# Kernel tuning notes

Hardware: AMD Instinct MI355X
Metric: run time of the kernel (lower is better)

## Reference

```python
"""Two-layer hybrid autoregressive decoder trunk with post-LN DeepNorm residuals.
Layer 0 (even): one combined input projection feeds two parallel head groups:
  A = multi-scale causal mean pooling (PoolFormer style, windows 2/4/8/16, pool(x) - x)
  B = multi-scale retention (RetNet, chunkwise recurrent form, rotary relative phase)
  whose outputs are concatenated into one output projection; then a PEER channel mixer.
Layer 1 (odd): HGRN2 gated linear recurrence with state expansion (chunkwise form),
  then a PEER channel mixer.
Each sub-layer: h <- LayerNorm(alpha * h + sublayer(h)).
Input x: (BATCH, SEQ, D_MODEL) float32. Output: (BATCH, SEQ, D_MODEL).
"""
import jax
import jax.numpy as jnp
from jax import lax

D_MODEL = 1024
BATCH = 8
SEQ = 4096
DEPTH = 2

POOL_WINDOWS = (2, 4, 8, 16)
N_POOL_GROUPS = len(POOL_WINDOWS)
POOL_WIDTH = D_MODEL // 2
POOL_GROUP = POOL_WIDTH // N_POOL_GROUPS
RET_HEADS = 4
RET_QK_DIM = 64
RET_V_DIM = 128
RET_WIDTH = RET_HEADS * RET_V_DIM
RET_CHUNK = 128
ROPE_BASE = 10000.0
AB_SPLITS = (POOL_WIDTH,
             POOL_WIDTH + RET_HEADS * RET_QK_DIM,
             POOL_WIDTH + 2 * RET_HEADS * RET_QK_DIM,
             POOL_WIDTH + 2 * RET_HEADS * RET_QK_DIM + RET_WIDTH)
AB_IN = POOL_WIDTH + 2 * RET_HEADS * RET_QK_DIM + 2 * RET_WIDTH
AB_OUT_IN = POOL_WIDTH + RET_WIDTH
HGRN_HEADS = 8
HGRN_EXPAND = 128
HGRN_FDIM = HGRN_HEADS * HGRN_EXPAND
HGRN_V_DIM = D_MODEL // HGRN_HEADS
HGRN_CHUNK = 32
C_SPLITS = (HGRN_FDIM, 2 * HGRN_FDIM, 2 * HGRN_FDIM + D_MODEL)
C_IN = 2 * HGRN_FDIM + 2 * D_MODEL
PEER_HEADS = 8
PEER_NKEYS = 128
PEER_EXPERTS = PEER_NKEYS * PEER_NKEYS
PEER_KEY_DIM = 256
PEER_HALF = PEER_KEY_DIM // 2
PEER_TOPK = 16
PEER_BLOCK = 128
DN_ALPHA = (2 * DEPTH) ** 0.25
DN_BETA = (8 * DEPTH) ** -0.25
LN_EPS = 1e-5
N_EVEN = (DEPTH + 1) // 2
N_ODD = DEPTH // 2


def layer_norm(x, g, b):
    xf = x.astype(jnp.float32)
    mu = xf.mean(-1, keepdims=True)
    var = jnp.square(xf - mu).mean(-1, keepdims=True)
    return ((xf - mu) * lax.rsqrt(var + LN_EPS) * g + b).astype(x.dtype)


def head_layernorm(o, g):
    B_, S_, H, d = o.shape
    mu = o.mean(-1, keepdims=True)
    var = jnp.square(o - mu).mean(-1, keepdims=True)
    return ((o - mu) * lax.rsqrt(var + LN_EPS)).reshape(B_, S_, H * d) * g


def head_rmsnorm(o, g):
    B_, S_, H, d = o.shape
    y = o * lax.rsqrt(jnp.square(o).mean(-1, keepdims=True) + LN_EPS)
    return y.reshape(B_, S_, H * d) * g


def to_chunks(t, chunk, heads):
    B_, S_ = t.shape[0], t.shape[1]
    t = t.astype(jnp.float32).reshape(B_, S_ // chunk, chunk, heads, -1)
    return t.transpose(1, 0, 3, 2, 4)


def from_chunks(t):
    N, B_, H, C, d = t.shape
    return t.transpose(1, 0, 3, 2, 4).reshape(B_, N * C, H, d)


def pool_mixer(u, pool_w, pool_scale):
    B_, S_, _ = u.shape
    ug = u.astype(jnp.float32).reshape(B_, S_, N_POOL_GROUPS, POOL_GROUP)
    count = jnp.arange(1, S_ + 1, dtype=jnp.float32)
    outs = []
    for gi, w in enumerate(POOL_WINDOWS):
        xg = ug[:, :, gi]
        cs = jnp.cumsum(xg, axis=1)
        lagged = jnp.pad(cs, ((0, 0), (w, 0), (0, 0)))[:, :S_]
        mean = (cs - lagged) / jnp.minimum(count, float(w))[None, :, None]
        outs.append(mean - xg)
    p = jnp.stack(outs, axis=2).astype(u.dtype)
    y = jnp.einsum('bsgc,gcd->bsgd', p, pool_w).reshape(B_, S_, POOL_WIDTH)
    return y * pool_scale


def rotary(x, pos):
    half = x.shape[-1] // 2
    inv = 1.0 / (ROPE_BASE ** jnp.linspace(0.0, 1.0, half, dtype=jnp.float32))
    ang = pos[:, None] * inv[None, :]
    cos = jnp.cos(ang)[None, :, None, :]
    sin = jnp.sin(ang)[None, :, None, :]
    xf = x.astype(jnp.float32)
    x1, x2 = xf[..., :half], xf[..., half:]
    return jnp.concatenate([x1 * cos - x2 * sin, x2 * cos + x1 * sin], axis=-1)


def retention(q, k, v):
    C = RET_CHUNK
    H = q.shape[2]
    log_gamma = jnp.log1p(-jnp.exp2(-5.0 - jnp.arange(H, dtype=jnp.float32)))
    idx = jnp.arange(C, dtype=jnp.float32)
    diff = idx[:, None] - idx[None, :]
    dmask = jnp.where(diff >= 0, jnp.exp(log_gamma[:, None, None] * jnp.maximum(diff, 0.0)), 0.0)
    q_decay = jnp.exp(log_gamma[:, None] * (idx[None, :] + 1.0))[None, :, :, None]
    k_decay = jnp.exp(log_gamma[:, None] * (C - 1.0 - idx[None, :]))[None, :, :, None]
    chunk_decay = jnp.exp(log_gamma * C)[None, :, None, None]
    qc, kc, vc = to_chunks(q, C, H), to_chunks(k, C, H), to_chunks(v, C, H)
    scores = jnp.einsum('nbhcd,nbhsd->nbhcs', qc, kc) * dmask
    intra = jnp.einsum('nbhcs,nbhse->nbhce', scores, vc)

    def step(state, inp):
        q_n, k_n, v_n = inp
        cross = jnp.einsum('bhcd,bhde->bhce', q_n, state) * q_decay
        state = state * chunk_decay + jnp.einsum('bhsd,bhse->bhde', k_n * k_decay, v_n)
        return state, cross

    state0 = jnp.zeros((q.shape[0], H, q.shape[3], v.shape[3]), jnp.float32)
    _, cross = lax.scan(step, state0, (qc, kc, vc))
    return from_chunks(intra + cross)


def hgrn2_chunkwise(q, k, v, logf):
    C, H = HGRN_CHUNK, HGRN_HEADS
    qc, kc, vc, lc = (to_chunks(t, C, H) for t in (q, k, v, logf))
    b = jnp.cumsum(lc, axis=3)
    b_last = b[:, :, :, -1:, :]
    q_in = qc * jnp.exp(b)
    k_in = kc * jnp.exp(-b)
    k_out = kc * jnp.exp(b_last - b)
    causal = jnp.tril(jnp.ones((C, C), dtype=bool))
    scores = jnp.where(causal, jnp.einsum('nbhcd,nbhsd->nbhcs', q_in, k_in), 0.0)
    intra = jnp.einsum('nbhcs,nbhse->nbhce', scores, vc)
    chunk_decay = jnp.exp(b_last[:, :, :, 0, :])

    def step(state, inp):
        q_n, k_n, v_n, d_n = inp
        cross = jnp.einsum('bhcd,bhde->bhce', q_n, state)
        state = state * d_n[..., None] + jnp.einsum('bhsd,bhse->bhde', k_n, v_n)
        return state, cross

    state0 = jnp.zeros((q.shape[0], H, HGRN_EXPAND, HGRN_V_DIM), jnp.float32)
    _, cross = lax.scan(step, state0, (q_in, k_out, vc, chunk_decay))
    return from_chunks(intra + cross)


def mixer_ab(x, w_in, pool_w, pool_scale, ret_norm_g, w_out):
    B_, S_, _ = x.shape
    h = x @ w_in
    u, q, k, v, g = jnp.split(h, AB_SPLITS, axis=-1)
    y_a = pool_mixer(u, pool_w, pool_scale)
    pos = jnp.arange(S_, dtype=jnp.float32)
    q = rotary(q.reshape(B_, S_, RET_HEADS, RET_QK_DIM), pos)
    k = rotary(k.reshape(B_, S_, RET_HEADS, RET_QK_DIM), pos) * (RET_QK_DIM ** -0.5)
    o = retention(q, k, v.reshape(B_, S_, RET_HEADS, RET_V_DIM))
    y_b = head_layernorm(o, ret_norm_g) * jax.nn.silu(g.astype(jnp.float32))
    y = jnp.concatenate([y_a.astype(x.dtype), y_b.astype(x.dtype)], axis=-1)
    return y @ w_out


def mixer_c(x, w_in, lower_bound, norm_g, w_out):
    h = x @ w_in
    q, fz, i, g = jnp.split(h, C_SPLITS, axis=-1)
    f = lower_bound + (1.0 - lower_bound) * jax.nn.sigmoid(fz.astype(jnp.float32))
    o = hgrn2_chunkwise(q, 1.0 - f, i, jnp.log(f))
    y = head_rmsnorm(o, norm_g) * jax.nn.silu(g.astype(jnp.float32))
    return y.astype(x.dtype) @ w_out


def peer(x, w_q, sub_keys, u_tab, v_tab):
    B_, S_, D = x.shape
    xb = x.reshape((B_ * S_) // PEER_BLOCK, PEER_BLOCK, D)
    kk = PEER_TOPK * PEER_TOPK

    def block(xt):
        T = xt.shape[0]
        q = (xt @ w_q).reshape(T, PEER_HEADS, 2, PEER_HALF)
        s = jnp.einsum('thpd,hpkd->thpk', q, sub_keys).astype(jnp.float32)
        s_top, i_top = lax.top_k(s, PEER_TOPK)
        cand = (s_top[:, :, 0, :, None] + s_top[:, :, 1, None, :]).reshape(T, PEER_HEADS, kk)
        cand_id = (i_top[:, :, 0, :, None] * PEER_NKEYS + i_top[:, :, 1, None, :]).reshape(T, PEER_HEADS, kk)
        best, pos = lax.top_k(cand, PEER_TOPK)
        eid = jnp.take_along_axis(cand_id, pos, axis=-1)
        gate = jax.nn.softmax(best, axis=-1)
        u_sel = jnp.take(u_tab, eid, axis=0)
        v_sel = jnp.take(v_tab, eid, axis=0)
        act = jax.nn.gelu(jnp.einsum('td,thkd->thk', xt, u_sel).astype(jnp.float32), approximate=False)
        coef = (gate * act).astype(xt.dtype)
        return jnp.einsum('thk,thkd->td', coef, v_sel)

    return lax.map(block, xb).reshape(B_, S_, D)


def setup_inputs(seed: int = 0) -> dict:
    key = jax.random.key(seed)
    ks = jax.random.split(key, 16)

    def nrm(k, shape, scale):
        return jax.random.normal(k, shape, jnp.float32) * scale

    return {
        "x": nrm(ks[0], (BATCH, SEQ, D_MODEL), 1.0),
        "ab_w_in": nrm(ks[1], (N_EVEN, D_MODEL, AB_IN), D_MODEL ** -0.5),
        "pool_w": nrm(ks[2], (N_EVEN, N_POOL_GROUPS, POOL_GROUP, POOL_GROUP), POOL_GROUP ** -0.5),
        "pool_scale": 1.0 + nrm(ks[3], (N_EVEN, POOL_WIDTH), 0.02),
        "ret_norm_g": 1.0 + nrm(ks[4], (N_EVEN, RET_WIDTH), 0.02),
        "ab_w_out": nrm(ks[5], (N_EVEN, AB_OUT_IN, D_MODEL), AB_OUT_IN ** -0.5 * DN_BETA),
        "c_w_in": nrm(ks[6], (N_ODD, D_MODEL, C_IN), D_MODEL ** -0.5),
        "hgrn_lb": nrm(ks[7], (DEPTH, HGRN_FDIM), 0.1),
        "hgrn_norm_g": 1.0 + nrm(ks[8], (N_ODD, HGRN_HEADS * HGRN_V_DIM), 0.02),
        "c_w_out": nrm(ks[9], (N_ODD, D_MODEL, D_MODEL), D_MODEL ** -0.5 * DN_BETA),
        "peer_w_q": nrm(ks[10], (DEPTH, D_MODEL, PEER_HEADS * PEER_KEY_DIM), D_MODEL ** -0.5),
        "peer_sub_keys": nrm(ks[11], (DEPTH, PEER_HEADS, 2, PEER_NKEYS, PEER_HALF), PEER_HALF ** -0.5),
        "peer_u": nrm(ks[12], (DEPTH, PEER_EXPERTS, D_MODEL), D_MODEL ** -0.5),
        "peer_v": nrm(ks[13], (DEPTH, PEER_EXPERTS, D_MODEL), PEER_HEADS ** -0.5 * DN_BETA),
        "ln_g": 1.0 + nrm(ks[14], (DEPTH, 2, D_MODEL), 0.02),
        "ln_b": nrm(ks[15], (DEPTH, 2, D_MODEL), 0.02),
    }


def reference(x, ab_w_in, pool_w, pool_scale, ret_norm_g, ab_w_out, c_w_in, hgrn_lb,
              hgrn_norm_g, c_w_out, peer_w_q, peer_sub_keys, peer_u, peer_v, ln_g, ln_b):
    lb_p = jax.nn.softmax(hgrn_lb.astype(jnp.float32), axis=0)
    lower_bounds = jnp.cumsum(lb_p, axis=0) - lb_p[0]
    h = x
    for layer in range(DEPTH):
        j = layer // 2
        if layer % 2 == 0:
            mix = mixer_ab(h, ab_w_in[j], pool_w[j], pool_scale[j], ret_norm_g[j], ab_w_out[j])
        else:
            mix = mixer_c(h, c_w_in[j], lower_bounds[layer], hgrn_norm_g[j], c_w_out[j])
        h = layer_norm(DN_ALPHA * h + mix.astype(h.dtype), ln_g[layer, 0], ln_b[layer, 0])
        ffn = peer(h, peer_w_q[layer], peer_sub_keys[layer], peer_u[layer], peer_v[layer])
        h = layer_norm(DN_ALPHA * h + ffn.astype(h.dtype), ln_g[layer, 1], ln_b[layer, 1])
    return h
```

## Files before the change

### kernel.hip

```cpp
#include <hip/hip_runtime.h>
#include <cstdio>
#include <cstdint>

#ifndef MK_N_LAUNCHES
#define MK_N_LAUNCHES 1
#endif
#ifdef PROBE_L2
constexpr int NPHASE = 22;
#else
constexpr int NPHASE = 21;
#endif
#ifndef DUP_MASK
#define DUP_MASK 0u
#endif
constexpr int N_LAUNCHES = MK_N_LAUNCHES;

constexpr int BATCH = 8, SEQ = 4096, D = 1024, T = BATCH * SEQ;
constexpr int AB_IN = 2048, C_IN = 4096, NEXP = 16384;
constexpr float LN_EPS = 1e-5f;
constexpr float ALPHA = 1.41421356237309515f;
constexpr int NWAVES = 8, NTHR = 512;

constexpr size_t MiB = 1u << 20;
constexpr size_t WS_CTL = 0, CTL_ZERO_BYTES = 1 * MiB;
constexpr size_t WS_LB = 1 * MiB;
constexpr size_t WS_ROPE = 2 * MiB;
constexpr size_t WS_WABIN = 4 * MiB;
constexpr size_t WS_WABOUT = 8 * MiB;
constexpr size_t WS_WCIN = 10 * MiB;
constexpr size_t WS_WCOUT = 18 * MiB;
constexpr size_t WS_WQ = 20 * MiB;
constexpr size_t WS_KEYS = 28 * MiB;
constexpr size_t WS_DQU = 29 * MiB;
constexpr size_t WS_DQV = 29 * MiB + 131072;
constexpr size_t WS_U8 = 32 * MiB;
constexpr size_t WS_V8 = 64 * MiB;
constexpr size_t WS_POOLWT = 30 * MiB;
constexpr size_t WS_XB = 96 * MiB;
constexpr size_t WS_H0 = 160 * MiB;
constexpr size_t WS_LST = 288 * MiB;
constexpr size_t WS_Y = 320 * MiB;
constexpr size_t WS_H1 = 384 * MiB;
constexpr size_t WS_EID = 448 * MiB;
constexpr size_t WS_GATE = 464 * MiB;
constexpr size_t WS_CQ = 160 * MiB, WS_CK = 224 * MiB, WS_CV = 288 * MiB, WS_CG = 352 * MiB;
constexpr size_t WS_O = 416 * MiB;
constexpr size_t WS_Y2 = 160 * MiB;
constexpr size_t WS_Q1 = 224 * MiB;
constexpr size_t WS_DEC = 480 * MiB;
constexpr size_t WS_END = 484 * MiB;

constexpr int CW_BAR = 4096;
constexpr int LDS_BYTES = 147456;
constexpr int MISC_OFF = LDS_BYTES - 128;

#define GAS __attribute__((address_space(1)))
#define LAS __attribute__((address_space(3)))
typedef unsigned short bf16;
typedef unsigned v4u __attribute__((ext_vector_type(4)));
typedef unsigned v2u __attribute__((ext_vector_type(2)));
typedef float f32x4 __attribute__((ext_vector_type(4)));
typedef GAS unsigned gu32;
typedef short bf16x8 __attribute__((ext_vector_type(8)));
typedef int v8i __attribute__((ext_vector_type(8)));
typedef float f32x16 __attribute__((ext_vector_type(16)));
#define RLX_AGENT __ATOMIC_RELAXED, __HIP_MEMORY_SCOPE_AGENT
#define LDS_WAIT() asm volatile("s_waitcnt lgkmcnt(0)" ::: "memory")
__device__ __forceinline__ unsigned f2bf(float f) { unsigned u = __builtin_bit_cast(unsigned, f); return (u + 0x7fffu + ((u >> 16) & 1u)) >> 16; }
__device__ __forceinline__ unsigned pk2(float lo, float hi) { return f2bf(lo) | (f2bf(hi) << 16); }
__device__ __forceinline__ float bf2f(unsigned b) { return __builtin_bit_cast(float, b << 16); }
__device__ __forceinline__ float bflo(unsigned w) { return __builtin_bit_cast(float, w << 16); }
__device__ __forceinline__ float bfhi(unsigned w) { return __builtin_bit_cast(float, w & 0xffff0000u); }
__device__ __forceinline__ float wave_sum(float v) {
#pragma unroll
    for (int o = 1; o < 64; o <<= 1) v += __shfl_xor(v, o);
    return v;
}

#define XB_TMO      128
#define XB_XCNT(j)  (256  + 64 * (j))
#define XB_XSUB(j)  (1280 + 64 * (j))
#define XB_XGEN(j)  (2304 + 64 * (j))
#define XB_TOP      3328
#define XB_TOPGEN   3392
#define XCD_BAR_WORDS 3456
#define XB_SPIN_CAP (1u << 21)
__device__ __forceinline__ unsigned xb_ld(unsigned* p)              { return __hip_atomic_load(p, __ATOMIC_RELAXED, __HIP_MEMORY_SCOPE_AGENT); }
__device__ __forceinline__ unsigned xb_add(unsigned* p, unsigned v) { return __hip_atomic_fetch_add(p, v, __ATOMIC_RELAXED, __HIP_MEMORY_SCOPE_AGENT); }
__device__ __forceinline__ unsigned xb_xcc_id() { return (unsigned)__builtin_amdgcn_s_getreg((3 << 11) | 20) & 0xFu; }
#define XB_SPIN(cond, bar) do { unsigned _sp = 0; while (cond) { __builtin_amdgcn_s_sleep(1); \
    if ((++_sp & 255u) == 0u) { if (xb_ld(&(bar)[XB_TMO])) break; if (_sp > XB_SPIN_CAP) { atomicAdd(&(bar)[XB_TMO], 1u); break; } } } } while (0)
struct XcdBarrier { unsigned* bar; unsigned x; volatile LAS unsigned* st; };
__device__ __forceinline__ XcdBarrier xcd_barrier_post(unsigned* bar, volatile LAS unsigned* st) {
    XcdBarrier b; b.bar = bar; b.x = xb_xcc_id(); b.st = st;
    if (threadIdx.x == 0) (void)xb_add(&bar[XB_XCNT(b.x)], 1u);
    return b;
}
__device__ __forceinline__ void xcd_barrier_complete(unsigned* bar, unsigned x, unsigned& nloc, unsigned& nx) {
    const unsigned G = gridDim.x * gridDim.y * gridDim.z;
    unsigned sum, cnt, mine, sp = 0u;
    for (;;) {
        sum = 0u; cnt = 0u; mine = 0u;
#pragma unroll
        for (unsigned j = 0; j < 16; ++j) { const unsigned c = xb_ld(&bar[XB_XCNT(j)]); sum += c; cnt += (c > 0u) ? 1u : 0u; mine = (j == x) ? c : mine; }
        if (sum == G) break;
        __builtin_amdgcn_s_sleep(1);
        if ((++sp & 255u) == 0u) { if (xb_ld(&bar[XB_TMO])) break; if (sp > XB_SPIN_CAP) { atomicAdd(&bar[XB_TMO], 1u); break; } }
    }
    nloc = mine > 0u ? mine : 1u; nx = cnt > 0u ? cnt : 1u;
}
__device__ __forceinline__ void xcd_barrier(const XcdBarrier& b) {
    asm volatile("s_waitcnt vmcnt(0)" ::: "memory");
    __syncthreads();
    if (threadIdx.x == 0) {
        unsigned* bar = b.bar;
        __builtin_amdgcn_s_waitcnt(0);
        unsigned nloc = b.st[0], nx = b.st[1];
        if (nloc == 0u) { xcd_barrier_complete(bar, b.x, nloc, nx); b.st[0] = nloc; b.st[1] = nx; }
        const unsigned old = xb_add(&bar[XB_XSUB(b.x)], 1u);
        const unsigned gen = old / nloc;
        if (old + 1u == (gen + 1u) * nloc) {
            __builtin_amdgcn_fence(__ATOMIC_RELEASE, "agent");
            asm volatile("s_waitcnt vmcnt(0)" ::: "memory");
            const unsigned og = xb_add(&bar[XB_TOP], 1u);
            const unsigned tg = og / nx;
            if (og + 1u == (tg + 1u) * nx) xb_add(&bar[XB_TOPGEN], 1u);
            else XB_SPIN(xb_ld(&bar[XB_TOPGEN]) == tg, bar);
            __builtin_amdgcn_fence(__ATOMIC_ACQUIRE, "agent");
            xb_add(&bar[XB_XGEN(b.x)], 1u);
            asm volatile("s_waitcnt vmcnt(0)" ::: "memory");
        } else {
            XB_SPIN(xb_ld(&bar[XB_XGEN(b.x)]) == gen, bar);
            __builtin_amdgcn_fence(__ATOMIC_ACQUIRE, "agent");
            asm volatile("s_waitcnt vmcnt(0)" ::: "memory");
        }
    }
    __syncthreads();
}

__device__ __forceinline__ void p0_transpose_item(const float* W, int K, int N, bf16* WT, LAS float* scr, int item, int lane) {
    const int nblk = N / 32, kb = item / nblk, nb = item % nblk, k0 = 64 * kb, n0 = 32 * nb;
#pragma unroll 8
    for (int i = 0; i < 32; ++i) { const int kk = 2 * i + (lane >> 5); scr[kk * 33 + (lane & 31)] = W[(size_t)(k0 + kk) * N + n0 + (lane & 31)]; }
    LDS_WAIT(); asm volatile("" ::: "memory");
    const int c = lane & 7;
#pragma unroll
    for (int j = 0; j < 4; ++j) { const int n = (lane >> 3) + 8 * j; const LAS float* s = scr + (8 * c) * 33 + n;
        v4u o; o.x = pk2(s[0 * 33], s[1 * 33]); o.y = pk2(s[2 * 33], s[3 * 33]); o.z = pk2(s[4 * 33], s[5 * 33]); o.w = pk2(s[6 * 33], s[7 * 33]);
        *(GAS v4u*)(WT + (size_t)(n0 + n) * K + k0 + 8 * c) = o; }
    LDS_WAIT(); asm volatile("" ::: "memory");
}

template <class Epi>
__device__ __forceinline__ void gemm_naive(LAS unsigned char* lds, const bf16* A, const bf16* Bt, int M, int N, int K, const Epi& E) {
    LAS float* As = (LAS float*)lds;
    LAS float* Bs = As + 128 * 33;
    const int tid = threadIdx.x, tx = tid & 15, ty = tid >> 4;
    const int ntn = N / 128, ntiles = (M / 128) * ntn;
    for (int tile = blockIdx.x; tile < ntiles; tile += gridDim.x) {
        const int tm = tile / ntn, tn = tile % ntn;
        float acc[4][8];
#pragma unroll
        for (int i = 0; i < 4; ++i)
#pragma unroll
            for (int j = 0; j < 8; ++j) acc[i][j] = 0.f;
        for (int k0 = 0; k0 < K; k0 += 32) {
            { const int r = tid >> 2, kc = (tid & 3) * 8;
              const v4u va = *(const GAS v4u*)(A + (size_t)(tm * 128 + r) * K + k0 + kc);
              const v4u vb = *(const GAS v4u*)(Bt + (size_t)(tn * 128 + r) * K + k0 + kc);
              LAS float* pa = As + r * 33 + kc; LAS float* pb = Bs + r * 33 + kc;
              pa[0] = bflo(va.x); pa[1] = bfhi(va.x); pa[2] = bflo(va.y); pa[3] = bfhi(va.y); pa[4] = bflo(va.z); pa[5] = bfhi(va.z); pa[6] = bflo(va.w); pa[7] = bfhi(va.w);
              pb[0] = bflo(vb.x); pb[1] = bfhi(vb.x); pb[2] = bflo(vb.y); pb[3] = bfhi(vb.y); pb[4] = bflo(vb.z); pb[5] = bfhi(vb.z); pb[6] = bflo(vb.w); pb[7] = bfhi(vb.w); }
            __syncthreads();
#pragma unroll 8
            for (int kk = 0; kk < 32; ++kk) {
                float a[4], b[8];
#pragma unroll
                for (int i = 0; i < 4; ++i) a[i] = As[(ty * 4 + i) * 33 + kk];
#pragma unroll
                for (int j = 0; j < 8; ++j) b[j] = Bs[(tx + 16 * j) * 33 + kk];
#pragma unroll
                for (int i = 0; i < 4; ++i)
#pragma unroll
                    for (int j = 0; j < 8; ++j) acc[i][j] += a[i] * b[j];
            }
            __syncthreads();
        }
#pragma unroll
        for (int i = 0; i < 4; ++i)
#pragma unroll
            for (int j = 0; j < 8; ++j) E(tm * 128 + ty * 4 + i, tn * 128 + tx + 16 * j, acc[i][j]);
    }
}
struct EpiStore { bf16* O; int ldc;
    __device__ __forceinline__ void operator()(int r, int c, float v) const { O[(size_t)r * ldc + c] = (bf16)f2bf(v); } };
struct EpiResid { const bf16* X; float* Z;
    __device__ __forceinline__ void operator()(int r, int c, float v) const { Z[(size_t)r * D + c] = ALPHA * bf2f(X[(size_t)r * D + c]) + v; } };
struct EpiCIn { bf16 *CQ, *CK, *CV, *CG; const float* lb;
    __device__ __forceinline__ void operator()(int r, int c, float v) const {
        const int seg = c >> 10, cc = c & 1023; const size_t o = (size_t)r * D + cc;
        if (seg == 0) CQ[o] = (bf16)f2bf(v);
        else if (seg == 1) { const float k = (1.f - lb[cc]) / (1.f + expf(v)); CK[o] = (bf16)f2bf(k); }
        else if (seg == 2) CV[o] = (bf16)f2bf(v);
        else CG[o] = (bf16)f2bf(v);
    } };

namespace pg8 {
#define PG8_LAS __attribute__((address_space(3)))
typedef unsigned short bf16_t;
typedef short bf16x8 __attribute__((ext_vector_type(8)));
typedef float f32x4 __attribute__((ext_vector_type(4)));
typedef unsigned u32x4 __attribute__((ext_vector_type(4)));
constexpr int BM = 256, BK = 64, HALF = 128, HTB = HALF * BK * 2  , STAGE_BYTES = 8 * HTB, NXCD = 8, WGM = 8;

__host__ __device__ __forceinline__ int lds_byte(int r, int c) { const int st = (r >> 4) * 2 + (c >> 5), rr = r & 15, cc = c & 31, ob = rr * 64 + cc * 2; return st * 1024 + (ob ^ (((ob >> 9) & 1) << 5)); }
__host__ __device__ __forceinline__ void stage_rc(int b, int& R, int& C) { const int st = b / 1024, sb = b % 1024, swz = sb ^ (((sb >> 9) & 1) << 5); R = (st >> 1) * 16 + swz / 64; C = (st & 1) * 32 + (swz % 64) / 2; }
__host__ __device__ __forceinline__ int perm32(int rho) { const int n = rho >> 4, i = rho & 15; return 8 * (i >> 2) + 4 * n + (i & 3); }

struct Unit { int pm, pn; };
struct Gemm { const bf16_t* A; const bf16_t* Bt; int M, N, K; };

struct StaticOrder {
// ... 964 lines not shown
#pragma unroll
    for (int i = 0; i < 16; ++i) GROW(wB, i, V8, e0, 16 + i);
    for (;;) {
        const int tn = t + NGW; const bool has_next = tn < T;
        v2u nxr[4]; int ne0 = e0, ne1 = e1; float nc0 = 0.f, nc1 = 0.f;
        if (has_next) {
#pragma unroll
            for (int j = 0; j < 4; ++j) nxr[j] = *((const GAS v2u*)(X + (size_t)tn * D) + lane + 64 * j);
            ne0 = EID[(size_t)tn * 128 + lane] & EMASK; ne1 = EID[(size_t)tn * 128 + 64 + lane] & EMASK; nc0 = COEF[(size_t)tn * 128 + lane]; nc1 = COEF[(size_t)tn * 128 + 64 + lane];
        }
        f32x2 acc[8];
#pragma unroll
        for (int j = 0; j < 8; ++j) acc[j] = (f32x2){0.f, 0.f};
#define VBATCH(w, CREG, BASE, NEREG, NBASE) { const int cr_ = __builtin_bit_cast(int, (CREG)); \
            _Pragma("unroll") for (int i = 0; i < 16; ++i) { const float cf = __builtin_bit_cast(float, __builtin_amdgcn_readlane(cr_, (BASE) + i)); const f32x2 c2 = (f32x2){cf, cf}; \
                acc[0] = FMA2(c2, CVT4(w[i].x, 0), acc[0]); acc[1] = FMA2(c2, CVT4(w[i].x, 1), acc[1]); \
                acc[2] = FMA2(c2, CVT4(w[i].x, 2), acc[2]); acc[3] = FMA2(c2, CVT4(w[i].x, 3), acc[3]); \
                acc[4] = FMA2(c2, CVT4(w[i].y, 0), acc[4]); acc[5] = FMA2(c2, CVT4(w[i].y, 1), acc[5]); \
                acc[6] = FMA2(c2, CVT4(w[i].y, 2), acc[6]); acc[7] = FMA2(c2, CVT4(w[i].y, 3), acc[7]); \
                GROW(w, i, V8, NEREG, (NBASE) + i); if ((i & 3) == 3) __builtin_amdgcn_sched_barrier(0); } }
        VBATCH(wA, c0, 0, e0, 32) VBATCH(wB, c0, 16, e0, 48) VBATCH(wA, c0, 32, e1, 0) VBATCH(wB, c0, 48, e1, 16)
        VBATCH(wA, c1, 0, e1, 32) VBATCH(wB, c1, 16, e1, 48) VBATCH(wA, c1, 32, ne0, 0) VBATCH(wB, c1, 48, ne0, 16)
#undef VBATCH
        float sm = 0.f;
#pragma unroll
        for (int j = 0; j < 4; ++j) { acc[2 * j] = (f32x2){bflo(xr[j].x), bfhi(xr[j].x)} * ALPHA + acc[2 * j]; acc[2 * j + 1] = (f32x2){bflo(xr[j].y), bfhi(xr[j].y)} * ALPHA + acc[2 * j + 1];
            sm += (acc[2 * j].x + acc[2 * j].y) + (acc[2 * j + 1].x + acc[2 * j + 1].y); }
        const float mean = wave_sum(sm) * (1.f / D); float s2 = 0.f;
#pragma unroll
        for (int j = 0; j < 8; ++j) { acc[j] = acc[j] - mean; s2 += acc[j].x * acc[j].x + acc[j].y * acc[j].y; }
        const float rstd = 1.f / sqrtf(wave_sum(s2) * (1.f / D) + LN_EPS);
#pragma unroll
        for (int j = 0; j < 4; ++j) { const f32x4 gg = *((const GAS f32x4*)g + lane + 64 * j), b4 = *((const GAS f32x4*)bb + lane + 64 * j);
            const f32x4 o = (f32x4){acc[2 * j].x, acc[2 * j].y, acc[2 * j + 1].x, acc[2 * j + 1].y} * rstd * gg + b4;
            if (FINAL) *((GAS f32x4*)(Of + (size_t)t * D) + lane + 64 * j) = o;
            else { v2u wo; wo.x = pk2(o.x, o.y); wo.y = pk2(o.z, o.w); *((GAS v2u*)(Ob + (size_t)t * D) + lane + 64 * j) = wo; } }
        if (!has_next) break;
        t = tn; e0 = ne0; e1 = ne1; c0 = nc0; c1 = nc1;
#pragma unroll
        for (int j = 0; j < 4; ++j) xr[j] = nxr[j];
    }
    }
}


template <bool FINAL>
__device__ __forceinline__ void phase_gather_v_mfma(const bf16* X, const int* EID, const float* COEF, const unsigned char* V4, const float* g, const float* bb, bf16* Ob, float* Of) {
    const int tid = threadIdx.x, lane = tid & 63, wave = tid >> 6;
    const int gw = blockIdx.x * NWAVES + wave, NGW = gridDim.x * NWAVES;
    const int n = lane & 31, hh = lane >> 5;
    unsigned mask[4];
#pragma unroll
    for (int d = 0; d < 4; ++d) mask[d] = (hh == (n >> 4) && d == ((n & 15) >> 2)) ? (0xFFu << (8 * (n & 3))) : 0u;
    float gl[16], bl[16];
#pragma unroll
    for (int r = 0; r < 16; ++r) { const int col = 32 * ((r & 3) + 8 * (r >> 2) + 4 * hh) + n; gl[r] = g[col]; bl[r] = bb[col]; }
    const unsigned laneoff = 16u * (unsigned)n;
    int t = gw;
    if (t < T) {
    int e0 = EID[(size_t)t * 128 + lane], e1 = EID[(size_t)t * 128 + 64 + lane];
    float c0 = COEF[(size_t)t * 128 + lane], c1 = COEF[(size_t)t * 128 + 64 + lane];
    v4u ring[16];
#define VLOADA(slot, ereg, lsel) { const int el_ = __shfl((ereg), (lsel) + hh); ring[slot] = *(const GAS v4u*)(V4 + (((unsigned)el_ << 9) + laneoff)); }
#pragma unroll
    for (int j = 0; j < 16; ++j) VLOADA(j, e0, 2 * j)
    for (;;) {
        const int tn = t + NGW; const bool has_next = tn < T;
        int ne0 = e0, ne1 = e1; float nc0 = 0.f, nc1 = 0.f;
        if (has_next) { ne0 = EID[(size_t)tn * 128 + lane]; ne1 = EID[(size_t)tn * 128 + 64 + lane]; nc0 = COEF[(size_t)tn * 128 + lane]; nc1 = COEF[(size_t)tn * 128 + 64 + lane]; }
        unsigned short xs[16];
#pragma unroll
        for (int r = 0; r < 16; ++r) xs[r] = X[(size_t)t * D + 32 * ((r & 3) + 8 * (r >> 2) + 4 * hh) + n];
        float cm = fmaxf(fabsf(c0), fabsf(c1));
#pragma unroll
        for (int o = 1; o < 64; o <<= 1) cm = fmaxf(cm, __shfl_xor(cm, o));
        unsigned ex = (__float_as_uint(cm) >> 23) & 0xffu; ex = ex < 8u ? 8u : ex;
        const float S = __uint_as_float((261u - ex) << 23), invS = __uint_as_float((ex - 7u) << 23);
        const unsigned wq = (unsigned)__builtin_amdgcn_cvt_pk_fp8_f32(c0 * S, c1 * S, 0, false);
        const int rep0 = (int)((wq & 0xffu) * 0x01010101u), rep1 = (int)(((wq >> 8) & 0xffu) * 0x01010101u);
        f32x16 acc;
#pragma unroll
        for (int r = 0; r < 16; ++r) acc[r] = 0.f;
#pragma unroll
        for (int J = 0; J < 64; ++J) {
            const int ra = __builtin_amdgcn_readlane((J >> 5) ? rep1 : rep0, (2 * J) & 63), rb = __builtin_amdgcn_readlane((J >> 5) ? rep1 : rep0, ((2 * J) & 63) + 1);
            v8i A, B;
            A[0] = (int)ring[J & 15].x; A[1] = (int)ring[J & 15].y; A[2] = (int)ring[J & 15].z; A[3] = (int)ring[J & 15].w; A[4] = 0; A[5] = 0; A[6] = 0; A[7] = 0;
#pragma unroll
            for (int d = 0; d < 4; ++d) { B[d] = ra & (int)mask[d]; B[4 + d] = rb & (int)mask[d]; }
            acc = __builtin_amdgcn_mfma_scale_f32_32x32x64_f8f6f4(A, B, acc, 4, 0, 0, 0x7f7f7f7f, 0, 0x7f7f7f7f);
            if (J + 16 < 64) { VLOADA(J & 15, ((J + 16) >> 5) ? e1 : e0, (2 * (J + 16)) & 63) }
            else { VLOADA(J & 15, ne0, 2 * (J + 16 - 64)) }
            if ((J & 3) == 3) __builtin_amdgcn_sched_barrier(0);
        }
        float z[16]; float sm = 0.f;
#pragma unroll
        for (int r = 0; r < 16; ++r) { const float av = acc[r]; z[r] = ALPHA * bf2f(xs[r]) + av * invS; sm += z[r]; }
        const float mean = wave_sum(sm) * (1.f / D); float s2 = 0.f;
#pragma unroll
        for (int r = 0; r < 16; ++r) { z[r] -= mean; s2 += z[r] * z[r]; }
        const float rstd = 1.f / sqrtf(wave_sum(s2) * (1.f / D) + LN_EPS);
#pragma unroll
        for (int r = 0; r < 16; ++r) { const int col = 32 * ((r & 3) + 8 * (r >> 2) + 4 * hh) + n; const float o = z[r] * rstd * gl[r] + bl[r];
            if (FINAL) Of[(size_t)t * D + col] = o; else Ob[(size_t)t * D + col] = (bf16)f2bf(o); }
        if (!has_next) break;
        t = tn; e0 = ne0; e1 = ne1; c0 = nc0; c1 = nc1;
    }
#undef VLOADA
    }
}
__device__ __forceinline__ void phase_hgrn_prep(unsigned char* ws, float* scratch  ) {
    const int tid = threadIdx.x, lane = tid & 63, wave = tid >> 6;
    const int gw = blockIdx.x * NWAVES + wave, NGW = gridDim.x * NWAVES;
    bf16* CQ = (bf16*)(ws + WS_CQ); bf16* CK = (bf16*)(ws + WS_CK); const bf16* CV = (const bf16*)(ws + WS_CV);
    bf16* KOT = (bf16*)scratch; bf16* VT = (bf16*)scratch + (size_t)T * D; float* DEC = (float*)(ws + WS_DEC);
    for (int item = gw; item < 1024 * 8; item += NGW) {
        const int g = item >> 3, h = item & 7; const size_t t0 = (size_t)g * 32;
        float k0[32], k1[32], b0[32], b1[32]; float c0 = 0.f, c1 = 0.f;
#pragma unroll
        for (int s2 = 0; s2 < 32; ++s2) { const size_t o = (t0 + s2) * D + h * 128 + 2 * lane;
            const unsigned kw = *(const GAS unsigned*)(CK + o), qw = *(const GAS unsigned*)(CQ + o);
            const float ka = bflo(kw), kb = bfhi(kw);
            c0 += __logf(1.f - ka); c1 += __logf(1.f - kb);
            k0[s2] = ka; k1[s2] = kb; b0[s2] = c0; b1[s2] = c1;
            *(GAS unsigned*)(CQ + o) = pk2(bflo(qw) * __expf(c0), bfhi(qw) * __expf(c1));
            *(GAS unsigned*)(CK + o) = pk2(ka * __expf(-c0), kb * __expf(-c1)); }
        { GAS v4u* r0 = (GAS v4u*)(KOT + ((size_t)g * 1024 + h * 128 + 2 * lane) * 32);
#pragma unroll
          for (int j = 0; j < 4; ++j) { v4u w;
              w.x = pk2(k0[8 * j + 0] * __expf(c0 - b0[8 * j + 0]), k0[8 * j + 1] * __expf(c0 - b0[8 * j + 1])); w.y = pk2(k0[8 * j + 2] * __expf(c0 - b0[8 * j + 2]), k0[8 * j + 3] * __expf(c0 - b0[8 * j + 3]));
              w.z = pk2(k0[8 * j + 4] * __expf(c0 - b0[8 * j + 4]), k0[8 * j + 5] * __expf(c0 - b0[8 * j + 5])); w.w = pk2(k0[8 * j + 6] * __expf(c0 - b0[8 * j + 6]), k0[8 * j + 7] * __expf(c0 - b0[8 * j + 7]));
              r0[j] = w; }
#pragma unroll
          for (int j = 0; j < 4; ++j) { v4u w;
              w.x = pk2(k1[8 * j + 0] * __expf(c1 - b1[8 * j + 0]), k1[8 * j + 1] * __expf(c1 - b1[8 * j + 1])); w.y = pk2(k1[8 * j + 2] * __expf(c1 - b1[8 * j + 2]), k1[8 * j + 3] * __expf(c1 - b1[8 * j + 3]));
              w.z = pk2(k1[8 * j + 4] * __expf(c1 - b1[8 * j + 4]), k1[8 * j + 5] * __expf(c1 - b1[8 * j + 5])); w.w = pk2(k1[8 * j + 6] * __expf(c1 - b1[8 * j + 6]), k1[8 * j + 7] * __expf(c1 - b1[8 * j + 7]));
              r0[4 + j] = w; } }
        *(GAS v2u*)(DEC + (size_t)g * 1024 + h * 128 + 2 * lane) = (v2u){__float_as_uint(__expf(c0)), __float_as_uint(__expf(c1))};
        { unsigned va[16], vb[16];
#pragma unroll
          for (int j = 0; j < 16; ++j) { const unsigned w0 = *(const GAS unsigned*)(CV + (t0 + 2 * j) * D + h * 128 + 2 * lane), w1 = *(const GAS unsigned*)(CV + (t0 + 2 * j + 1) * D + h * 128 + 2 * lane);
              va[j] = (w0 & 0xffffu) | (w1 << 16); vb[j] = (w0 >> 16) | (w1 & 0xffff0000u); }
          GAS v4u* r0 = (GAS v4u*)(VT + ((size_t)g * 1024 + h * 128 + 2 * lane) * 32);
#pragma unroll
          for (int j = 0; j < 4; ++j) { r0[j] = (v4u){va[4 * j], va[4 * j + 1], va[4 * j + 2], va[4 * j + 3]}; r0[4 + j] = (v4u){vb[4 * j], vb[4 * j + 1], vb[4 * j + 2], vb[4 * j + 3]}; } }
    }
}
__device__ __forceinline__ void phase_hgrn_scan(LAS unsigned char* lds, unsigned char* ws, const float* scratch) {
    const int tid = threadIdx.x, lane = tid & 63, wave = __builtin_amdgcn_readfirstlane(tid >> 6);
    const int c = lane & 31, hh = lane >> 5;
    const bf16* QI = (const bf16*)(ws + WS_CQ); const bf16* KI = (const bf16*)(ws + WS_CK);
    const bf16* KOT = (const bf16*)scratch; const bf16* VT = (const bf16*)scratch + (size_t)T * D; const float* DEC = (const float*)(ws + WS_DEC);
    bf16* O = (bf16*)(ws + WS_O);
    constexpr int BUF = 30720, O_KI = 0, O_QI = 8704, O_KOT = 17408, O_VT = 27648, O_DEC = 30208, O_ST = 61440, O_P = 70144;
    for (int item = blockIdx.x; item < 256; item += gridDim.x) {
        const int es = item & 3, h = (item >> 2) & 7, b = item >> 5;
        __syncthreads();
        for (int i = tid; i < 8704 / 16; i += NTHR) *(LAS v4u*)(lds + O_ST + i * 16) = (v4u){0u, 0u, 0u, 0u};
        f32x16 S[4];
#pragma unroll
        for (int blk = 0; blk < 4; ++blk)
#pragma unroll
            for (int r = 0; r < 16; ++r) S[blk][r] = 0.f;
        v4u rk, rq, ro, rx;
        auto load_chunk = [&](int n) {
            const size_t gch = (size_t)b * 128 + n, t0 = gch * 32;
            rk = *(const GAS v4u*)(KI + (t0 + (tid >> 4)) * D + h * 128 + 8 * (tid & 15));
            rq = *(const GAS v4u*)(QI + (t0 + (tid >> 4)) * D + h * 128 + 8 * (tid & 15));
            ro = *(const GAS v4u*)(KOT + (gch * 1024 + h * 128 + (tid >> 2)) * 32 + 8 * (tid & 3));
            if (tid < 128) rx = *(const GAS v4u*)(VT + (gch * 1024 + h * 128 + es * 32 + (tid >> 2)) * 32 + 8 * (tid & 3));
            else if (tid < 160) rx = *(const GAS v4u*)(DEC + gch * 1024 + h * 128 + 4 * (tid - 128));
        };
        auto store_chunk = [&](int bufi) {
            LAS unsigned char* bp = lds + bufi * BUF;
            *(LAS v4u*)(bp + O_KI + (tid >> 4) * 272 + (tid & 15) * 16) = rk;
            *(LAS v4u*)(bp + O_QI + (tid >> 4) * 272 + (tid & 15) * 16) = rq;
            *(LAS v4u*)(bp + O_KOT + (tid >> 2) * 80 + (tid & 3) * 16) = ro;
            if (tid < 128) *(LAS v4u*)(bp + O_VT + (tid >> 2) * 80 + (tid & 3) * 16) = rx;
            else if (tid < 160) *(LAS v4u*)(bp + O_DEC + (tid - 128) * 16) = rx;
        };
        load_chunk(0); store_chunk(0); load_chunk(1);
        __syncthreads();
        for (int n = 0; n < 128; ++n) {
            if (n + 1 < 128) store_chunk((n + 1) & 1);
            if (n + 2 < 128) load_chunk(n + 2);
            if (wave == 0) {
                LAS unsigned char* bp = lds + (n & 1) * BUF;
                const size_t t0 = ((size_t)b * 128 + n) * 32;
                bf16x8 qf[8];
                f32x16 sc;
#pragma unroll
                for (int r = 0; r < 16; ++r) sc[r] = 0.f;
#pragma unroll
                for (int ks = 0; ks < 8; ++ks) { const bf16x8 kf = *(const LAS bf16x8*)(bp + O_KI + c * 272 + (16 * ks + 8 * hh) * 2);
                    qf[ks] = *(const LAS bf16x8*)(bp + O_QI + c * 272 + (16 * ks + 8 * hh) * 2);
                    sc = __builtin_amdgcn_mfma_f32_32x32x16_bf16(kf, qf[ks], sc, 0, 0, 0); }
#pragma unroll
                for (int g4 = 0; g4 < 4; ++g4) { float m[4];
#pragma unroll
                    for (int q = 0; q < 4; ++q) { const float sv = sc[4 * g4 + q]; m[q] = (8 * g4 + 4 * hh + q <= c) ? sv : 0.f; }
                    *(LAS v2u*)(lds + O_P + c * 80 + (8 * g4 + 4 * hh) * 2) = (v2u){pk2(m[0], m[1]), pk2(m[2], m[3])}; }
                bf16x8 vf[2];
                f32x16 o;
#pragma unroll
                for (int r = 0; r < 16; ++r) o[r] = 0.f;
#pragma unroll
                for (int ks = 0; ks < 2; ++ks) { const bf16x8 pf = *(const LAS bf16x8*)(lds + O_P + c * 80 + (16 * ks + 8 * hh) * 2);
                    vf[ks] = *(const LAS bf16x8*)(bp + O_VT + c * 80 + (16 * ks + 8 * hh) * 2);
                    o = __builtin_amdgcn_mfma_f32_32x32x16_bf16(pf, vf[ks], o, 0, 0, 0); }
#pragma unroll
                for (int ks = 0; ks < 8; ++ks) { const bf16x8 sf = *(const LAS bf16x8*)(lds + O_ST + c * 272 + (16 * ks + 8 * hh) * 2);
                    o = __builtin_amdgcn_mfma_f32_32x32x16_bf16(qf[ks], sf, o, 0, 0, 0); }
#pragma unroll
                for (int r = 0; r < 16; ++r) { const float ov = o[r]; O[(t0 + (r & 3) + 8 * (r >> 2) + 4 * hh) * D + h * 128 + es * 32 + c] = (bf16)f2bf(ov); }
#pragma unroll
                for (int blk = 0; blk < 4; ++blk) {
#pragma unroll
                    for (int g4 = 0; g4 < 4; ++g4) { const f32x4 dv = *(const LAS f32x4*)(bp + O_DEC + (32 * blk + 8 * g4 + 4 * hh) * 4);
                        S[blk][4 * g4 + 0] *= dv.x; S[blk][4 * g4 + 1] *= dv.y; S[blk][4 * g4 + 2] *= dv.z; S[blk][4 * g4 + 3] *= dv.w; }
#pragma unroll
                    for (int ks = 0; ks < 2; ++ks) { const bf16x8 af = *(const LAS bf16x8*)(bp + O_KOT + (32 * blk + c) * 80 + (16 * ks + 8 * hh) * 2);
                        S[blk] = __builtin_amdgcn_mfma_f32_32x32x16_bf16(af, vf[ks], S[blk], 0, 0, 0); }
#pragma unroll
                    for (int g4 = 0; g4 < 4; ++g4) { const float s0 = S[blk][4 * g4 + 0], s1 = S[blk][4 * g4 + 1], s2 = S[blk][4 * g4 + 2], s3 = S[blk][4 * g4 + 3];
                        *(LAS v2u*)(lds + O_ST + c * 272 + (32 * blk + 8 * g4 + 4 * hh) * 2) = (v2u){pk2(s0, s1), pk2(s2, s3)}; }
                }
            }
            __syncthreads();
        }
    }
}
__device__ __forceinline__ void phase_hgrn_norm(const float* norm_g, unsigned char* ws) {
    const int tid = threadIdx.x, lane = tid & 63, wave = tid >> 6;
    const int gw = blockIdx.x * NWAVES + wave, NGW = gridDim.x * NWAVES;
    const bf16* O = (const bf16*)(ws + WS_O); const bf16* CG = (const bf16*)(ws + WS_CG); bf16* Y2 = (bf16*)(ws + WS_Y2);
    for (int t = gw; t < T; t += NGW) {
        const v4u a0 = *((const GAS v4u*)(O + (size_t)t * D) + lane * 2), a1 = *((const GAS v4u*)(O + (size_t)t * D) + lane * 2 + 1);
        const v4u g0 = *((const GAS v4u*)(CG + (size_t)t * D) + lane * 2), g1 = *((const GAS v4u*)(CG + (size_t)t * D) + lane * 2 + 1);
        float o[16], gv[16];
        o[0] = bflo(a0.x); o[1] = bfhi(a0.x); o[2] = bflo(a0.y); o[3] = bfhi(a0.y); o[4] = bflo(a0.z); o[5] = bfhi(a0.z); o[6] = bflo(a0.w); o[7] = bfhi(a0.w);
        o[8] = bflo(a1.x); o[9] = bfhi(a1.x); o[10] = bflo(a1.y); o[11] = bfhi(a1.y); o[12] = bflo(a1.z); o[13] = bfhi(a1.z); o[14] = bflo(a1.w); o[15] = bfhi(a1.w);
        gv[0] = bflo(g0.x); gv[1] = bfhi(g0.x); gv[2] = bflo(g0.y); gv[3] = bfhi(g0.y); gv[4] = bflo(g0.z); gv[5] = bfhi(g0.z); gv[6] = bflo(g0.w); gv[7] = bfhi(g0.w);
        gv[8] = bflo(g1.x); gv[9] = bfhi(g1.x); gv[10] = bflo(g1.y); gv[11] = bfhi(g1.y); gv[12] = bflo(g1.z); gv[13] = bfhi(g1.z); gv[14] = bflo(g1.w); gv[15] = bfhi(g1.w);
        float sq = 0.f;
#pragma unroll
        for (int j = 0; j < 16; ++j) sq += o[j] * o[j];
        sq += __shfl_xor(sq, 1); sq += __shfl_xor(sq, 2); sq += __shfl_xor(sq, 4);
        const float r = 1.f / sqrtf(sq * (1.f / 128.f) + LN_EPS);
        float y[16];
#pragma unroll
        for (int j = 0; j < 16; ++j) { const float sg = gv[j] / (1.f + expf(-gv[j])); y[j] = o[j] * r * norm_g[lane * 16 + j] * sg; }
        v4u w0, w1; w0.x = pk2(y[0], y[1]); w0.y = pk2(y[2], y[3]); w0.z = pk2(y[4], y[5]); w0.w = pk2(y[6], y[7]);
        w1.x = pk2(y[8], y[9]); w1.y = pk2(y[10], y[11]); w1.z = pk2(y[12], y[13]); w1.w = pk2(y[14], y[15]);
        *((GAS v4u*)(Y2 + (size_t)t * D) + lane * 2) = w0; *((GAS v4u*)(Y2 + (size_t)t * D) + lane * 2 + 1) = w1;
    }
}

struct Args { const float* in[16]; float* out; unsigned char* ws; int ph_lo, ph_hi, li, pad; };
__global__ void __launch_bounds__(NTHR, 2) mk_fwd(Args args) {
    extern __shared__ __attribute__((aligned(16))) unsigned char lds_raw[];
    LAS unsigned char* lds = (LAS unsigned char*)lds_raw;
    volatile LAS unsigned* MISC = (volatile LAS unsigned*)(lds + MISC_OFF);
    const int tid = threadIdx.x;
    unsigned char* ws = args.ws;
    gu32* ctl = (gu32*)(ws + WS_CTL);
    if (tid < 32) ((LAS unsigned*)(lds + MISC_OFF))[tid] = 0u;
    __syncthreads();
    XcdBarrier bar; bar.bar = (unsigned*)ctl + CW_BAR; bar.x = 0; bar.st = nullptr;
    if (N_LAUNCHES == 1) bar = xcd_barrier_post((unsigned*)ctl + CW_BAR, MISC + 8);
    const int lo = args.ph_lo, hi = args.ph_hi;
#define IN(k) (lo <= (k) && (k) < hi)
#define SEAM(k) do { if (IN(k) && IN((k) + 1)) xcd_barrier(bar); } while (0)
    const float* const* in = args.in;
    bf16* XB = (bf16*)(ws + WS_XB); bf16* H0 = (bf16*)(ws + WS_H0); bf16* Y = (bf16*)(ws + WS_Y); bf16* H1 = (bf16*)(ws + WS_H1);
    int* EID = (int*)(ws + WS_EID); float* GATE = (float*)(ws + WS_GATE);
    float* Z = args.out;

    int ph_ = 0;
#define PH_BEGIN if (lo <= ph_ && ph_ < hi) for (int rep_ = 0; rep_ < 1 + (int)((DUP_MASK >> ph_) & 1u); ++rep_) {
#define PH_END } if (lo <= ph_ && ph_ + 1 < hi) xcd_barrier(bar); ++ph_;
      PH_BEGIN phase_prologue(lds, in, ws); phase_convert_tables(in[12], in[13], ws); PH_END
      PH_BEGIN pg8::Gemm g{XB, (const bf16*)(ws + WS_WABIN), T, AB_IN, D}; pg8::StaticOrder S; S.init(T, AB_IN, (int)gridDim.x, (int)blockIdx.x); pg8::EpiBf16<0> E{H0, AB_IN, nullptr, 0, 0, 1.f};
                     pg8::gemm_phase<pg8::EpiBf16<0>, pg8::StaticOrder, true, true>(lds, g, S, E); PH_END
      PH_BEGIN phase_ret_local(lds, ws); PH_END
      PH_BEGIN phase_ret_prefix(ws); PH_END
      PH_BEGIN phase_ret_out_pool_fast(lds, in, ws); PH_END
      PH_BEGIN pg8::Gemm g{Y, (const bf16*)(ws + WS_WABOUT), T, D, D}; pg8::StaticOrder S; S.init(T, D, (int)gridDim.x, (int)blockIdx.x); pg8::EpiResidF32 E{XB, Z};
                     pg8::gemm_phase<pg8::EpiResidF32, pg8::StaticOrder, true, true>(lds, g, S, E); PH_END
      PH_BEGIN phase_ln(Z, H1, in[14], in[15]); PH_END
      PH_BEGIN pg8::Gemm g{H1, (const bf16*)(ws + WS_WQ), T, 2048, D}; pg8::StaticOrder S; S.init(T, 2048, (int)gridDim.x, (int)blockIdx.x); pg8::EpiBf16<0> E{H0  , 2048, nullptr, 0, 0, 1.f};
                     pg8::gemm_phase<pg8::EpiBf16<0>, pg8::StaticOrder, true, true>(lds, g, S, E); PH_END
      PH_BEGIN phase_topk_fast(lds, H0, (const bf16*)(ws + WS_KEYS), EID, GATE); PH_END
      PH_BEGIN phase_gather_u(H1, EID, GATE, ws + WS_U8, (const float*)(ws + WS_DQU), (const float*)(ws + WS_DQV)); PH_END
      PH_BEGIN phase_gather_v_mfma<false>(H1, EID, GATE, ws + WS_V8, in[14] + D, in[15] + D, XB  , nullptr); PH_END
#ifdef PROBE_L2
    PH_BEGIN phase_gather_v<false, PROBE_L2>(H1, EID, GATE, ws + WS_V8, in[14] + D, in[15] + D, Y  , nullptr); PH_END
#endif
      PH_BEGIN pg8::Gemm g{XB, (const bf16*)(ws + WS_WCIN), T, C_IN, D}; pg8::StaticOrder S; S.init(T, C_IN, (int)gridDim.x, (int)blockIdx.x);
                      pg8::EpiCInF E2{(bf16*)(ws + WS_CQ), (bf16*)(ws + WS_CK), (bf16*)(ws + WS_CV), (bf16*)(ws + WS_CG), (const float*)(ws + WS_LB)};
                      pg8::gemm_phase<pg8::EpiCInF, pg8::StaticOrder, true, true>(lds, g, S, E2); PH_END
      PH_BEGIN phase_hgrn_prep(ws, args.out); PH_END
      PH_BEGIN phase_hgrn_scan(lds, ws, args.out); PH_END
      PH_BEGIN phase_hgrn_norm(in[8], ws); PH_END
      PH_BEGIN pg8::Gemm g{(const bf16*)(ws + WS_Y2), (const bf16*)(ws + WS_WCOUT), T, D, D}; pg8::StaticOrder S; S.init(T, D, (int)gridDim.x, (int)blockIdx.x); pg8::EpiResidF32 E{XB, Z};
                      pg8::gemm_phase<pg8::EpiResidF32, pg8::StaticOrder, true, true>(lds, g, S, E); PH_END
      PH_BEGIN phase_ln(Z, H1  , in[14] + 2 * D, in[15] + 2 * D); PH_END
      PH_BEGIN pg8::Gemm g{H1, (const bf16*)(ws + WS_WQ) + (size_t)2048 * D, T, 2048, D}; pg8::StaticOrder S; S.init(T, 2048, (int)gridDim.x, (int)blockIdx.x); pg8::EpiBf16<0> E{(bf16*)(ws + WS_Q1), 2048, nullptr, 0, 0, 1.f};
                      pg8::gemm_phase<pg8::EpiBf16<0>, pg8::StaticOrder, true, true>(lds, g, S, E); PH_END
      PH_BEGIN phase_topk_fast(lds, (const bf16*)(ws + WS_Q1), (const bf16*)(ws + WS_KEYS) + (size_t)8 * 2 * 128 * 128, EID, GATE); PH_END
      PH_BEGIN phase_gather_u(H1, EID, GATE, ws + WS_U8 + (size_t)NEXP * 512, (const float*)(ws + WS_DQU) + NEXP, (const float*)(ws + WS_DQV) + NEXP); PH_END
      PH_BEGIN phase_gather_v_mfma<true>(H1, EID, GATE, ws + WS_V8 + (size_t)NEXP * 512, in[14] + 3 * D, in[15] + 3 * D, nullptr, args.out); PH_END
#undef PH_BEGIN
#undef PH_END
#undef IN
#undef SEAM
}

extern "C" void kernel_launch(void* const* d_in, const int* in_sizes, int n_in, void* d_out, int out_size, void* d_ws, size_t ws_size, hipStream_t stream) {
    static int grid = 0;
    if (grid == 0) {
        if (n_in != 16 || in_sizes[0] != T * D || out_size != T * D || ws_size < WS_END) { fprintf(stderr, "kernel_launch: unexpected problem (n_in %d, in0 %d, out %d, ws %zu); nothing launched\n", n_in, n_in > 0 ? in_sizes[0] : -1, out_size, ws_size); grid = -1; return; }
        int dev = 0, cus = 0;
        if (hipGetDevice(&dev) != hipSuccess || hipDeviceGetAttribute(&cus, hipDeviceAttributeMultiprocessorCount, dev) != hipSuccess) { grid = -1; return; }
        if (hipFuncSetAttribute((const void*)mk_fwd, hipFuncAttributeMaxDynamicSharedMemorySize, LDS_BYTES) != hipSuccess) { fprintf(stderr, "kernel_launch: hipFuncSetAttribute failed\n"); grid = -1; return; }
        (void)hipGetLastError();
        grid = cus;
    }
    if (grid < 0) return;
    if (hipMemsetAsync((char*)d_ws + WS_CTL, 0, CTL_ZERO_BYTES, stream) != hipSuccess) return;
    Args a{};
    for (int i = 0; i < 16; ++i) a.in[i] = (const float*)d_in[i];
    a.out = (float*)d_out; a.ws = (unsigned char*)d_ws;
    for (int li = 0; li < N_LAUNCHES; ++li) {
        a.ph_lo = (N_LAUNCHES == 1) ? 0 : li; a.ph_hi = (N_LAUNCHES == 1) ? NPHASE : li + 1; a.li = li;
        hipLaunchKernelGGL(mk_fwd, dim3(grid), dim3(NTHR), LDS_BYTES, stream, a);
        if (hipPeekAtLastError() != hipSuccess) { fprintf(stderr, "kernel_launch: launch %d failed\n", li); break; }
    }
}
```

Measured before the change: 2.856 ms.

## Pipeline HGRN scan: triple-buffer chunks, offload scores to second wave, use hardware bf16 convert

The HGRN2 chunk scan now triple-buffers its LDS staging and computes the masked intra-chunk score matrix one chunk ahead on wave 1, while wave 0 handles only the serial state update and output. Global-to-LDS loads move off waves 0/1 to the remaining six waves, each handling up to five pieces, so the serial wave no longer issues global loads. The bf16 pack helper now uses the hardware float-to-bf16 vector conversion instead of manual rounding. The cost is more LDS use, more registers per loader thread, and the hardware conversion may round NaN or denormal inputs differently from the old code.

```diff
diff --git a/kernel.hip b/kernel.hip
--- a/kernel.hip
+++ b/kernel.hip
@@ -66,8 +66,10 @@
 typedef float f32x16 __attribute__((ext_vector_type(16)));
 #define RLX_AGENT __ATOMIC_RELAXED, __HIP_MEMORY_SCOPE_AGENT
 #define LDS_WAIT() asm volatile("s_waitcnt lgkmcnt(0)" ::: "memory")
-__device__ __forceinline__ unsigned f2bf(float f) { unsigned u = __builtin_bit_cast(unsigned, f); return (u + 0x7fffu + ((u >> 16) & 1u)) >> 16; }
-__device__ __forceinline__ unsigned pk2(float lo, float hi) { return f2bf(lo) | (f2bf(hi) << 16); }
+typedef __bf16 hwbf16x2 __attribute__((ext_vector_type(2)));
+typedef float hwf32x2 __attribute__((ext_vector_type(2)));
+__device__ __forceinline__ unsigned pk2(float lo, float hi) { const hwf32x2 v = {lo, hi}; const hwbf16x2 b = __builtin_convertvector(v, hwbf16x2); return __builtin_bit_cast(unsigned, b); }
+__device__ __forceinline__ unsigned f2bf(float f) { return pk2(f, 0.f) & 0xffffu; }
 __device__ __forceinline__ float bf2f(unsigned b) { return __builtin_bit_cast(float, b << 16); }
 __device__ __forceinline__ float bflo(unsigned w) { return __builtin_bit_cast(float, w << 16); }
 __device__ __forceinline__ float bfhi(unsigned w) { return __builtin_bit_cast(float, w & 0xffff0000u); }
@@ -1338,7 +1340,7 @@
     const bf16* QI = (const bf16*)(ws + WS_CQ); const bf16* KI = (const bf16*)(ws + WS_CK);
     const bf16* KOT = (const bf16*)scratch; const bf16* VT = (const bf16*)scratch + (size_t)T * D; const float* DEC = (const float*)(ws + WS_DEC);
     bf16* O = (bf16*)(ws + WS_O);
-    constexpr int BUF = 30720, O_KI = 0, O_QI = 8704, O_KOT = 17408, O_VT = 27648, O_DEC = 30208, O_ST = 61440, O_P = 70144;
+    constexpr int BUF = 30720, O_KI = 0, O_QI = 8704, O_KOT = 17408, O_VT = 27648, O_DEC = 30208, O_ST = 3 * BUF, O_P = O_ST + 8704, NPIECE = 1696;
     for (int item = blockIdx.x; item < 256; item += gridDim.x) {
         const int es = item & 3, h = (item >> 2) & 7, b = item >> 5;
         __syncthreads();
@@ -1348,55 +1350,73 @@
         for (int blk = 0; blk < 4; ++blk)
 #pragma unroll
             for (int r = 0; r < 16; ++r) S[blk][r] = 0.f;
-        v4u rk, rq, ro, rx;
+        v4u rg[5];
+        const int lt = tid - 128;
+        auto piece_src = [&](int n, int q) -> const GAS v4u* {
+            const size_t gch = (size_t)b * 128 + n, t0 = gch * 32;
+            if (q < 512) return (const GAS v4u*)(KI + (t0 + (q >> 4)) * D + h * 128 + 8 * (q & 15));
+            if (q < 1024) { const int u = q - 512; return (const GAS v4u*)(QI + (t0 + (u >> 4)) * D + h * 128 + 8 * (u & 15)); }
+            if (q < 1536) { const int u = q - 1024; return (const GAS v4u*)(KOT + (gch * 1024 + h * 128 + (u >> 2)) * 32 + 8 * (u & 3)); }
+            if (q < 1664) { const int u = q - 1536; return (const GAS v4u*)(VT + (gch * 1024 + h * 128 + es * 32 + (u >> 2)) * 32 + 8 * (u & 3)); }
+            return (const GAS v4u*)(DEC + gch * 1024 + h * 128 + 4 * (q - 1664));
+        };
+        auto piece_dst = [&](int q) -> int {
+            if (q < 512) return O_KI + (q >> 4) * 272 + (q & 15) * 16;
+            if (q < 1024) { const int u = q - 512; return O_QI + (u >> 4) * 272 + (u & 15) * 16; }
+            if (q < 1536) { const int u = q - 1024; return O_KOT + (u >> 2) * 80 + (u & 3) * 16; }
+            if (q < 1664) { const int u = q - 1536; return O_VT + (u >> 2) * 80 + (u & 3) * 16; }
+            return O_DEC + (q - 1664) * 16;
+        };
         auto load_chunk = [&](int n) {
-            const size_t gch = (size_t)b * 128 + n, t0 = gch * 32;
-            rk = *(const GAS v4u*)(KI + (t0 + (tid >> 4)) * D + h * 128 + 8 * (tid & 15));
-            rq = *(const GAS v4u*)(QI + (t0 + (tid >> 4)) * D + h * 128 + 8 * (tid & 15));
-            ro = *(const GAS v4u*)(KOT + (gch * 1024 + h * 128 + (tid >> 2)) * 32 + 8 * (tid & 3));
-            if (tid < 128) rx = *(const GAS v4u*)(VT + (gch * 1024 + h * 128 + es * 32 + (tid >> 2)) * 32 + 8 * (tid & 3));
-            else if (tid < 160) rx = *(const GAS v4u*)(DEC + gch * 1024 + h * 128 + 4 * (tid - 128));
+            if (lt >= 0) {
+#pragma unroll
+                for (int i = 0; i < 5; ++i) { const int q = lt + 384 * i; if (q < NPIECE) rg[i] = *piece_src(n, q); }
+            }
         };
         auto store_chunk = [&](int bufi) {
-            LAS unsigned char* bp = lds + bufi * BUF;
-            *(LAS v4u*)(bp + O_KI + (tid >> 4) * 272 + (tid & 15) * 16) = rk;
-            *(LAS v4u*)(bp + O_QI + (tid >> 4) * 272 + (tid & 15) * 16) = rq;
-            *(LAS v4u*)(bp + O_KOT + (tid >> 2) * 80 + (tid & 3) * 16) = ro;
-            if (tid < 128) *(LAS v4u*)(bp + O_VT + (tid >> 2) * 80 + (tid & 3) * 16) = rx;
-            else if (tid < 160) *(LAS v4u*)(bp + O_DEC + (tid - 128) * 16) = rx;
+            if (lt >= 0) {
+#pragma unroll
+                for (int i = 0; i < 5; ++i) { const int q = lt + 384 * i; if (q < NPIECE) *(LAS v4u*)(lds + bufi * BUF + piece_dst(q)) = rg[i]; }
+            }
         };
-        load_chunk(0); store_chunk(0); load_chunk(1);
+        auto scores = [&](int n) {
+            LAS unsigned char* bp = lds + (n % 3) * BUF; LAS unsigned char* pi = lds + O_P + (n & 1) * 2560;
+            f32x16 sc;
+#pragma unroll
+            for (int r = 0; r < 16; ++r) sc[r] = 0.f;
+#pragma unroll
+            for (int ks = 0; ks < 8; ++ks) { const bf16x8 kf = *(const LAS bf16x8*)(bp + O_KI + c * 272 + (16 * ks + 8 * hh) * 2);
+                const bf16x8 qf = *(const LAS bf16x8*)(bp + O_QI + c * 272 + (16 * ks + 8 * hh) * 2);
+                sc = __builtin_amdgcn_mfma_f32_32x32x16_bf16(kf, qf, sc, 0, 0, 0); }
+#pragma unroll
+            for (int g4 = 0; g4 < 4; ++g4) { float m[4];
+#pragma unroll
+                for (int q = 0; q < 4; ++q) { const float sv = sc[4 * g4 + q]; m[q] = (8 * g4 + 4 * hh + q <= c) ? sv : 0.f; }
+                *(LAS v2u*)(pi + c * 80 + (8 * g4 + 4 * hh) * 2) = (v2u){pk2(m[0], m[1]), pk2(m[2], m[3])}; }
+        };
+        load_chunk(0); store_chunk(0); load_chunk(1); store_chunk(1); load_chunk(2);
+        __syncthreads();
+        if (wave == 1) scores(0);
         __syncthreads();
         for (int n = 0; n < 128; ++n) {
-            if (n + 1 < 128) store_chunk((n + 1) & 1);
-            if (n + 2 < 128) load_chunk(n + 2);
+            if (n + 2 < 128) store_chunk((n + 2) % 3);
+            if (n + 3 < 128) load_chunk(n + 3);
+            if (wave == 1 && n + 1 < 128) scores(n + 1);
             if (wave == 0) {
-                LAS unsigned char* bp = lds + (n & 1) * BUF;
+                LAS unsigned char* bp = lds + (n % 3) * BUF; LAS unsigned char* pi = lds + O_P + (n & 1) * 2560;
                 const size_t t0 = ((size_t)b * 128 + n) * 32;
-                bf16x8 qf[8];
-                f32x16 sc;
-#pragma unroll
-                for (int r = 0; r < 16; ++r) sc[r] = 0.f;
-#pragma unroll
-                for (int ks = 0; ks < 8; ++ks) { const bf16x8 kf = *(const LAS bf16x8*)(bp + O_KI + c * 272 + (16 * ks + 8 * hh) * 2);
-                    qf[ks] = *(const LAS bf16x8*)(bp + O_QI + c * 272 + (16 * ks + 8 * hh) * 2);
-                    sc = __builtin_amdgcn_mfma_f32_32x32x16_bf16(kf, qf[ks], sc, 0, 0, 0); }
-#pragma unroll
-                for (int g4 = 0; g4 < 4; ++g4) { float m[4];
-#pragma unroll
-                    for (int q = 0; q < 4; ++q) { const float sv = sc[4 * g4 + q]; m[q] = (8 * g4 + 4 * hh + q <= c) ? sv : 0.f; }
-                    *(LAS v2u*)(lds + O_P + c * 80 + (8 * g4 + 4 * hh) * 2) = (v2u){pk2(m[0], m[1]), pk2(m[2], m[3])}; }
                 bf16x8 vf[2];
                 f32x16 o;
 #pragma unroll
                 for (int r = 0; r < 16; ++r) o[r] = 0.f;
 #pragma unroll
-                for (int ks = 0; ks < 2; ++ks) { const bf16x8 pf = *(const LAS bf16x8*)(lds + O_P + c * 80 + (16 * ks + 8 * hh) * 2);
+                for (int ks = 0; ks < 2; ++ks) { const bf16x8 pf = *(const LAS bf16x8*)(pi + c * 80 + (16 * ks + 8 * hh) * 2);
                     vf[ks] = *(const LAS bf16x8*)(bp + O_VT + c * 80 + (16 * ks + 8 * hh) * 2);
                     o = __builtin_amdgcn_mfma_f32_32x32x16_bf16(pf, vf[ks], o, 0, 0, 0); }
 #pragma unroll
-                for (int ks = 0; ks < 8; ++ks) { const bf16x8 sf = *(const LAS bf16x8*)(lds + O_ST + c * 272 + (16 * ks + 8 * hh) * 2);
-                    o = __builtin_amdgcn_mfma_f32_32x32x16_bf16(qf[ks], sf, o, 0, 0, 0); }
+                for (int ks = 0; ks < 8; ++ks) { const bf16x8 qf = *(const LAS bf16x8*)(bp + O_QI + c * 272 + (16 * ks + 8 * hh) * 2);
+                    const bf16x8 sf = *(const LAS bf16x8*)(lds + O_ST + c * 272 + (16 * ks + 8 * hh) * 2);
+                    o = __builtin_amdgcn_mfma_f32_32x32x16_bf16(qf, sf, o, 0, 0, 0); }
 #pragma unroll
                 for (int r = 0; r < 16; ++r) { const float ov = o[r]; O[(t0 + (r & 3) + 8 * (r >> 2) + 4 * hh) * D + h * 128 + es * 32 + c] = (bf16)f2bf(ov); }
 #pragma unroll
```

New measurement: 2.787 ms. 1.02x faster.
